# Optimization experiments

Hardware: AMD Instinct MI355X
Metric: run time of the kernel (lower is better)

The kernel has to match this reference:

```python
import math
import jax, jax.numpy as jnp
from jax import lax
import numpy as np

D_MODEL = 1024
BATCH = 8
SEQ = 2048
DEPTH = 2
DEC_BATCH = 128
DEC_SEQ = 8
PAST_LEN = 16384

MIX_W = D_MODEL // 2
N_BRANCH = 4
RET_HEADS = 4
RET_DK = MIX_W // RET_HEADS
RET_DV = MIX_W // RET_HEADS
RET_CHUNK = 64
ROPE_BASE = 10000.0
SSD_HEADDIM = 64
SSD_HEADS = MIX_W // SSD_HEADDIM
SSD_GROUPS = 2
SSD_HPG = SSD_HEADS // SSD_GROUPS
SSD_STATE = 128
SSD_CONV = 4
SSD_CHUNK = 64
SSD_CONV_DIM = MIX_W + 2 * SSD_GROUPS * SSD_STATE
HG_HEADS = 4
HG_DK = MIX_W // HG_HEADS
HG_DV = MIX_W // HG_HEADS
HG_CHUNK = 64
S5_GROUP = 16
S5_GROUPS = MIX_W // S5_GROUP
S5_STATE = 64
D_FF = 4 * D_MODEL
GATE_COLS = N_BRANCH * D_MODEL
IN_COLS = 4 * MIX_W + (MIX_W + SSD_CONV_DIM + SSD_HEADS) + 4 * MIX_W + MIX_W + GATE_COLS
EPS = 1e-6


def _rmsnorm(x, g):
    xf = x.astype(jnp.float32)
    y = xf * lax.rsqrt(jnp.mean(xf * xf, axis=-1, keepdims=True) + EPS)
    return (y * g.astype(jnp.float32)).astype(x.dtype)


def _head_groupnorm(o, g):
    mu = jnp.mean(o, axis=-1, keepdims=True)
    var = jnp.mean(jnp.square(o - mu), axis=-1, keepdims=True)
    return (o - mu) * lax.rsqrt(var + EPS) * g.astype(jnp.float32)


def _chunk_len(L, c):
    return c if L % c == 0 else L


def _to_chunks(a, c):
    B, L = a.shape[:2]
    return jnp.moveaxis(a.reshape((B, L // c, c) + a.shape[2:]), 1, 0)


def _from_chunks(a):
    a = jnp.moveaxis(a, 0, 1)
    return a.reshape((a.shape[0], a.shape[1] * a.shape[2]) + a.shape[3:])


def _masked_exp(mask, seg):
    return jnp.where(mask, jnp.exp(jnp.where(mask, seg, 0.0)), 0.0)


def _rope(x, pos):
    half = x.shape[-1] // 2
    inv = ROPE_BASE ** (-jnp.arange(half, dtype=jnp.float32) / half)
    ang = pos.astype(jnp.float32)[:, None] * inv[None, :]
    cos = jnp.cos(ang)[None, :, None, :]
    sin = jnp.sin(ang)[None, :, None, :]
    x1, x2 = x[..., :half], x[..., half:]
    return jnp.concatenate([x1 * cos - x2 * sin, x1 * sin + x2 * cos], axis=-1)


def _retention(q, k, v, pos, s0):
    L = q.shape[1]
    c = _chunk_len(L, RET_CHUNK)
    q = _rope(q, pos)
    k = _rope(k, pos) * (RET_DK ** -0.5)
    log_g = jnp.log(1.0 - 2.0 ** (-5.0 - jnp.arange(RET_HEADS, dtype=jnp.float32)))
    idx = jnp.arange(c, dtype=jnp.float32)
    diff = idx[:, None] - idx[None, :]
    dmat = jnp.where(diff >= 0, jnp.exp(log_g[:, None, None] * jnp.maximum(diff, 0.0)), 0.0)
    q_dec = jnp.exp(log_g[None, :] * (idx[:, None] + 1.0))
    k_dec = jnp.exp(log_g[None, :] * (c - 1.0 - idx[:, None]))
    chunk_dec = jnp.exp(log_g * c)

    def step(S, blk):
        qc, kc, vc = blk
        att = jnp.einsum('bihd,bjhd->bhij', qc, kc) * dmat
        o = jnp.einsum('bhij,bjhe->bihe', att, vc)
        o = o + jnp.einsum('bihd,bhde->bihe', qc * q_dec[None, :, :, None], S)
        S = S * chunk_dec[None, :, None, None] + jnp.einsum('bjhd,bjhe->bhde', kc * k_dec[None, :, :, None], vc)
        return S, o

    S, o = lax.scan(step, s0, (_to_chunks(q, c), _to_chunks(k, c), _to_chunks(v, c)))
    return _from_chunks(o), S


def _causal_conv(xbc, buf, w, b):
    L = xbc.shape[1]
    full = jnp.concatenate([buf, xbc], axis=1)
    w = w.astype(jnp.float32)
    out = b.astype(jnp.float32) + full[:, 0:L] * w[0]
    for j in range(1, SSD_CONV):
        out = out + full[:, j:j + L] * w[j]
    return jax.nn.silu(out), full[:, -(SSD_CONV - 1):]


def _ssd(x, dt_raw, bm, cm, s0, a_log, dt_bias, d_skip):
    L = x.shape[1]
    c = _chunk_len(L, SSD_CHUNK)
    A = -jnp.exp(a_log.astype(jnp.float32))
    dt = jax.nn.softplus(dt_raw + dt_bias.astype(jnp.float32))
    dA = dt * A
    xdt = x * dt[..., None]
    mask = jnp.tril(jnp.ones((c, c), dtype=bool))

    def step(S, blk):
        xdtc, dAc, bc, cc = blk
        cum = jnp.cumsum(dAc, axis=1)
        cum_t = jnp.moveaxis(cum, 1, -1)
        seg = cum_t[..., :, None] - cum_t[..., None, :]
        lmat = _masked_exp(mask, seg)
        cb = jnp.einsum('bign,bjgn->bgij', cc, bc)
        y = jnp.einsum('bgrij,bjgrp->bigrp', cb[:, :, None] * lmat, xdtc)
        y = y + jnp.einsum('bign,bgrpn->bigrp', cc, S) * jnp.exp(cum)[..., None]
        decay_end = jnp.exp(cum[:, -1:] - cum)
        S = S * jnp.exp(cum[:, -1])[..., None, None] + jnp.einsum('bjgn,bjgrp->bgrpn', bc, xdtc * decay_end[..., None])
        return S, y

    S, y = lax.scan(step, s0, tuple(_to_chunks(a, c) for a in (xdt, dA, bm, cm)))
    y = _from_chunks(y) + x * d_skip.astype(jnp.float32)[..., None]
    return y, S


def _hgrn2(q, f_logit, i, lb, s0):
    L = q.shape[1]
    c = _chunk_len(L, HG_CHUNK)
    q = jax.nn.silu(q)
    f = lb + (1.0 - lb) * jax.nn.sigmoid(f_logit)
    log_f = jnp.log(f)
    k = (1.0 - lb) * jax.nn.sigmoid(-f_logit)
    mask = jnp.tril(jnp.ones((c, c), dtype=bool))[:, :, None, None]

    def step(S, blk):
        qc, kc, ic, lfc = blk
        G = jnp.cumsum(lfc, axis=1)
        seg = G[:, :, None] - G[:, None, :]
        dec = _masked_exp(mask, seg)
        att = jnp.einsum('bijhd,bjhd->bhij', qc[:, :, None] * dec, kc)
        o = jnp.einsum('bhij,bjhe->bihe', att, ic)
        o = o + jnp.einsum('bihd,bhde->bihe', qc * jnp.exp(G), S)
        g_last = G[:, -1]
        S = S * jnp.exp(g_last)[..., None] + jnp.einsum('bjhd,bjhe->bhde', kc * jnp.exp(g_last[:, None] - G), ic)
        return S, o

    S, o = lax.scan(step, s0, tuple(_to_chunks(a, c) for a in (q, k, i, log_f)))
    return _from_chunks(o), S


def _cmul(ar, ai, br, bi):
    return ar * br - ai * bi, ar * bi + ai * br


def _s5_combine(e1, e2):
    a1r, a1i, b1r, b1i = e1
    a2r, a2i, b2r, b2i = e2
    ar, ai = _cmul(a2r, a2i, a1r, a1i)
    br, bi = _cmul(a2r, a2i, b1r, b1i)
    return ar, ai, br + b2r, bi + b2i


def _s5(u, h0_re, h0_im, a_re, a_im, b_re, b_im, c_re, c_im, d, log_dt, w_glu):
    B, L = u.shape[:2]
    a_re, a_im, b_re, b_im, c_re, c_im, d, log_dt = (t.astype(jnp.float32) for t in (a_re, a_im, b_re, b_im, c_re, c_im, d, log_dt))
    dt = jnp.exp(log_dt)[:, None]
    mag = jnp.exp(dt * a_re)
    ab_re, ab_im = mag * jnp.cos(dt * a_im), mag * jnp.sin(dt * a_im)
    den = a_re * a_re + a_im * a_im
    n_re, n_im = ab_re - 1.0, ab_im
    f_re = (n_re * a_re + n_im * a_im) / den
    f_im = (n_im * a_re - n_re * a_im) / den
    bb_re = f_re[..., None] * b_re - f_im[..., None] * b_im
    bb_im = f_re[..., None] * b_im + f_im[..., None] * b_re
    bu_re = jnp.einsum('blgm,gpm->blgp', u, bb_re)
    bu_im = jnp.einsum('blgm,gpm->blgp', u, bb_im)
    i_re, i_im = _cmul(ab_re, ab_im, h0_re, h0_im)
    bu_re = bu_re.at[:, 0].add(i_re)
    bu_im = bu_im.at[:, 0].add(i_im)
    a_re_t = jnp.broadcast_to(ab_re, bu_re.shape)
    a_im_t = jnp.broadcast_to(ab_im, bu_im.shape)
    _, _, h_re, h_im = lax.associative_scan(_s5_combine, (a_re_t, a_im_t, bu_re, bu_im), axis=1)
    y = jnp.einsum('gmp,blgp->blgm', c_re, h_re) - jnp.einsum('gmp,blgp->blgm', c_im, h_im) + d * u
    z = jax.nn.gelu(y.reshape(B, L, MIX_W))
    out = z * jax.nn.sigmoid(jnp.matmul(z, w_glu.astype(jnp.float32)))
    return out, h_re[:, -1], h_im[:, -1]


def _layer(x, st, p, lb, pos):
    B, L, _ = x.shape
    h = _rmsnorm(x, p['g_pre_mix'])
    proj = jnp.matmul(h, p['w_in']).astype(jnp.float32)
    sizes = (MIX_W,) * 4 + (MIX_W, SSD_CONV_DIM, SSD_HEADS) + (MIX_W,) * 4 + (MIX_W, GATE_COLS)
    (rq, rk, rv, rg, sz, sxbc, sdt, hq, hf, hi, hg, su, gl) = jnp.split(proj, np.cumsum(sizes)[:-1].tolist(), axis=-1)

    def heads(a, n):
        return a.reshape(B, L, n, a.shape[-1] // n)

    o_ret, s_ret = _retention(heads(rq, RET_HEADS), heads(rk, RET_HEADS), heads(rv, RET_HEADS), pos, st['ret'])
    o_ret = _head_groupnorm(o_ret, p['ret_gn']).reshape(B, L, MIX_W) * jax.nn.silu(rg)

    xbc, conv_new = _causal_conv(sxbc, st['conv'], p['ssd_conv_w'], p['ssd_conv_b'])
    xs, bm, cm = jnp.split(xbc, [MIX_W, MIX_W + SSD_GROUPS * SSD_STATE], axis=-1)
    grp = (SSD_GROUPS, SSD_HPG)
    y, s_ssd = _ssd(xs.reshape(B, L, SSD_GROUPS, SSD_HPG, SSD_HEADDIM), sdt.reshape(B, L, SSD_GROUPS, SSD_HPG),
                    bm.reshape(B, L, SSD_GROUPS, SSD_STATE), cm.reshape(B, L, SSD_GROUPS, SSD_STATE),
                    st['ssd'].reshape(B, SSD_GROUPS, SSD_HPG, SSD_HEADDIM, SSD_STATE),
                    p['ssd_a_log'].reshape(grp), p['ssd_dt_bias'].reshape(grp), p['ssd_d'].reshape(grp))
    y = y.reshape(B, L, MIX_W) * jax.nn.silu(sz)
    o_ssd = _rmsnorm(y.reshape(B, L, SSD_GROUPS, MIX_W // SSD_GROUPS), p['ssd_norm'].reshape(SSD_GROUPS, MIX_W // SSD_GROUPS)).reshape(B, L, MIX_W)
    s_ssd = s_ssd.reshape(B, SSD_HEADS, SSD_HEADDIM, SSD_STATE)

    o_hg, s_hg = _hgrn2(heads(hq, HG_HEADS), heads(hf, HG_HEADS), heads(hi, HG_HEADS), lb.reshape(HG_HEADS, HG_DK), st['hgrn'])
    o_hg = _rmsnorm(o_hg, p['hg_norm']).reshape(B, L, MIX_W) * jax.nn.sigmoid(hg)

# ... rest of the reference not shown
```

## Files before the change

kernel.hip:

```cpp
#include <hip/hip_runtime.h>
#include <hip/hip_cooperative_groups.h>
#include <cstdio>
#include <cstdint>
namespace cg = cooperative_groups;

#ifndef SINGLE_LAUNCH
#define SINGLE_LAUNCH 1
#endif
#ifndef ONLY
#define ONLY -1
#endif
#define EN(k) (ONLY < 0 || ONLY == (k))

typedef unsigned short u16;
using bf16x8 = __attribute__((ext_vector_type(8))) short;
using bf16x4 = __attribute__((ext_vector_type(4))) short;
using f32x4  = __attribute__((ext_vector_type(4))) float;
typedef unsigned u32x4 __attribute__((ext_vector_type(4)));
#define DI __device__ __forceinline__
#define MFMA16(a, b, c) __builtin_amdgcn_mfma_f32_16x16x32_bf16((a), (b), (c), 0, 0, 0)

constexpr int MTOK = 17408;
constexpr int MPR  = 16384;
constexpr int DM   = 1024;
// ... 503 lines not shown
    int tidv = threadIdx.x;
    asm volatile("" : "+v"(tidv));
    const int tid = tidv, lane = tid & 63, w = tid >> 6, r16 = lane & 15, quad = lane >> 4, lt = tid >> 4, lc = tid & 15;

    *(uint4*)(Raw + lt * 128 + lc * 8) = r0;
    *(uint4*)(Raw + 2048 + lt * 128 + lc * 8) = r1;
    *(uint4*)(Raw + 4096 + lt * 128 + lc * 8) = r2;
    if (MODE == 1) { if (lc < 2) Raw[6144 + lt * 2 + lc] = (u16)rdt; }
    const uint4 gc0 = g0;
    __syncthreads();
    if (ch + 1 < ch_end) load_raw(ch + 1);

    if (MODE == 0) {
      const int which = tid >> 7, pr = tid & 63, th = (tid >> 6) & 1;
      if (which == 1 || !light) {
        const u16* R = Raw + which * 2048;
        float sn, cs;
        sincos_red((float)(pos0 + t0 + th * 8) * rinv, sn, cs);
#pragma unroll
        for (int x = 0; x < 8; ++x) {
          const int t = th * 8 + x;
          float x1 = bf2f(R[t * 128 + pr]);
          float x2 = bf2f(R[t * 128 + pr + 64]);
          float y1 = x1 * cs - x2 * sn, y2 = x1 * sn + x2 * cs;
          if (which) {
            y1 *= 0.08838834764831845f; y2 *= 0.08838834764831845f;
            Ka[t * QS + pr] = f2bf(y1); Ka[t * QS + pr + 64] = f2bf(y2);
            float kd = __expf(lg * (float)(nvalid - 1 - t));
            KuT[pr * TS + t] = f2bf(y1 * kd);
            KuT[(pr + 64) * TS + t] = f2bf(y2 * kd);
          } else {
            Qa[t * QS + pr] = f2bf(y1); Qa[t * QS + pr + 64] = f2bf(y2);
          }
          float ncs = cs * rcD - sn * rsD;
          sn = sn * rcD + cs * rsD; cs = ncs;
        }
      }
      if (tid < 16) cdec[tid] = lg * (float)(tid + 1);
      sscale = __expf(lg * (float)nvalid);
    } else if (MODE == 2) {
      const int d = tid & 127, th = tid >> 7;
      float cl[8], kk[8], qv[8];
      float c = 0.f;
#pragma unroll
      for (int x = 0; x < 8; ++x) {
        const int t = th * 8 + x;
        kk[x] = 0.f; qv[x] = 0.f;
        if (t < nvalid) {
          float z = bf2f(Raw[2048 + t * 128 + d]);
          float sg = sigmoidf_(z);
          float f = lbv + (1.f - lbv) * sg;
          c += __logf(f);
          kk[x] = (1.f - lbv) * (1.f - sg);
          if (!light) qv[x] = siluf_(bf2f(Raw[t * 128 + d]));
        }
        cl[x] = c;
      }
      tot[th * 128 + d] = c;
      __syncthreads();
      const float c_lo = tot[d];
      const float c_all = c_lo + tot[128 + d];
      const float off = th ? c_lo : 0.f;
#pragma unroll
      for (int x = 0; x < 8; ++x) {
        const int t = th * 8 + x;
        const float ct = off + cl[x];
        if (!light) {
          Qa[t * QS + d] = f2bf(qv[x] * __expf(ct));
          Ka[t * QS + d] = f2bf(kk[x] * __expf(-ct));
        }
        KuT[d * TS + t] = f2bf(kk[x] * __expf(c_all - ct));
      }
      if (th == 0) { rsc[d] = __expf(c_all); hg_tot += c_all; }
    } else {
      if (tid < 32) {
        const int hl = tid >> 4, t = tid & 15;
        float dtv = 0.f, c = 0.f;
        if (t < nvalid) {
          dtv = softplusf_(bf2f(Raw[6144 + t * 2 + hl]) + dt_bias);
          c = dtv * dt_A;
        }
#pragma unroll
        for (int o = 1; o < 16; o <<= 1) {
          float v = __shfl_up(c, o, 16);
          if (t >= o) c += v;
        }
        cdec[hl * 16 + t] = c;
        dtl[hl * 16 + t] = dtv;
        if (t == 15) { clast[hl] = c; segacc[hl] += c; }
      }
      __syncthreads();
#pragma unroll
      for (int k = 0; k < 2; ++k) {
        const int ci = tid + 256 * k;
        if (ci < 256 || (ci < 384 && !light)) {
          const int hl = (ci < 128) ? (ci >> 6) : 0;
          const float cl = clast[hl];
          const u16* R = Raw + ((ci < 128) ? ci : ((ci < 256) ? (2048 + (ci - 128)) : (4096 + (ci - 256))));
#pragma unroll 4
          for (int t = 0; t < 16; ++t) {
            float v = 0.f;
            if (t < nvalid) {
              float raw = bf2f(R[t * 128]);
              float o = cb[k] + cprev[k][0] * cw[k][0] + cprev[k][1] * cw[k][1] + cprev[k][2] * cw[k][2] + raw * cw[k][3];
              cprev[k][0] = cprev[k][1]; cprev[k][1] = cprev[k][2]; cprev[k][2] = raw;
              v = siluf_(o);
            }
            if (ci < 128) {
              float dtv = dtl[hl * 16 + t];
              if (!light) { Xc[t * 128 + ci] = f2bf(v); VaT[ci * TS + t] = f2bf(v * dtv); }
              VuT[ci * TS + t] = f2bf(v * dtv * __expf(cl - cdec[hl * 16 + t]));
            } else if (ci < 256) {
              u16 a = f2bf(v);
              if (!light) Ka[t * QS + (ci - 128)] = a;
              KuT[(ci - 128) * TS + t] = a;
            } else {
              Qa[t * QS + (ci - 256)] = f2bf(v);
            }
          }
        }
      }
    }
    if (MODE != 1) {
      const int e = tid & 127, th = tid >> 7;
#pragma unroll
      for (int x = 0; x < 4; ++x) {
        const int t = th * 8 + 2 * x;
        unsigned lo = Raw[4096 + t * 128 + e], hi = Raw[4096 + (t + 1) * 128 + e];
        *(unsigned*)(VaT + e * TS + t) = lo | (hi << 16);
      }
    }
    __syncthreads();

    {
      const float* cd = cdec + ((MODE == 1) ? (w >> 1) * 16 : 0);
      bf16x8 attA;
      float rr[4];
      bf16x8 qf[4];
      if (!light) {
        f32x4 at = f32x4{0.f, 0.f, 0.f, 0.f};
#pragma unroll
        for (int s = 0; s < 4; ++s) {
          bf16x8 a = *(const bf16x8*)(Ka + r16 * QS + s * 32 + quad * 8);
          bf16x8 b = *(const bf16x8*)(Qa + r16 * QS + s * 32 + quad * 8);
          at = MFMA16(a, b, at);
        }
        float ci_ = (MODE != 2) ? cd[r16] : 0.f;
        float vv[4];
#pragma unroll
        for (int jj = 0; jj < 4; ++jj) {
          int j = quad * 4 + jj;
          float v = at[jj];
          if (MODE != 2) v *= __expf(fminf(ci_ - cd[j], 0.f));
          vv[jj] = (j <= r16) ? v : 0.f;
        }
        unsigned a01 = pack2(vv[0], vv[1]), a23 = pack2(vv[2], vv[3]);
        attA = __builtin_bit_cast(bf16x8, (u32x4){a01, a23, 0u, 0u});
#pragma unroll
        for (int jj = 0; jj < 4; ++jj) rr[jj] = (MODE != 2) ? __expf(cd[quad * 4 + jj]) : 1.f;
#pragma unroll
        for (int s = 0; s < 4; ++s) {
          bf16x4 lo = *(const bf16x4*)(Qa + r16 * QS + s * 32 + quad * 4);
          bf16x4 hi = *(const bf16x4*)(Qa + r16 * QS + s * 32 + 16 + quad * 4);
          qf[s] = bf16x8{lo[0], lo[1], lo[2], lo[3], hi[0], hi[1], hi[2], hi[3]};
        }
      }
      __syncthreads();
      if (!light) {
#pragma unroll
        for (int u = 0; u < NE; ++u) {
          const int e0 = (w * NE + u) * 16;
          bf16x4 v4 = *(const bf16x4*)(VaT + (e0 + r16) * TS + quad * 4);
          bf16x8 vb = bf16x8{v4[0], v4[1], v4[2], v4[3], 0, 0, 0, 0};
          f32x4 o1 = MFMA16(attA, vb, (f32x4{0.f, 0.f, 0.f, 0.f}));
          f32x4 o2 = f32x4{0.f, 0.f, 0.f, 0.f};
#pragma unroll
          for (int s = 0; s < 4; ++s) {
            u32x4 sp = {pack2(S[2 * s][u][0], S[2 * s][u][1]), pack2(S[2 * s][u][2], S[2 * s][u][3]),
                        pack2(S[2 * s + 1][u][0], S[2 * s + 1][u][1]), pack2(S[2 * s + 1][u][2], S[2 * s + 1][u][3])};
            o2 = MFMA16(qf[s], __builtin_bit_cast(bf16x8, sp), o2);
          }
#pragma unroll
          for (int jj = 0; jj < 4; ++jj) Of[(quad * 4 + jj) * OFS + e0 + r16] = o1[jj] + rr[jj] * o2[jj];
        }
      }
      float hs = 1.f;
      if (MODE == 0) hs = sscale;
      if (MODE == 1) hs = __expf(clast[w >> 1]);
#pragma unroll
      for (int u = 0; u < NE; ++u) {
        const int e0 = (w * NE + u) * 16;
        bf16x4 v4 = *(const bf16x4*)(VuT + (e0 + r16) * TS + quad * 4);
        bf16x8 vb = bf16x8{v4[0], v4[1], v4[2], v4[3], 0, 0, 0, 0};
#pragma unroll
        for (int t = 0; t < 8; ++t) {
          bf16x4 k4 = *(const bf16x4*)(KuT + (t * 16 + r16) * TS + quad * 4);
          bf16x8 ka = bf16x8{k4[0], k4[1], k4[2], k4[3], 0, 0, 0, 0};
          f32x4 sv = S[t][u];
          if (MODE == 2) {
            f32x4 r4 = *(const f32x4*)(rsc + t * 16 + quad * 4);
            sv[0] *= r4[0]; sv[1] *= r4[1]; sv[2] *= r4[2]; sv[3] *= r4[3];
          } else {
            sv[0] *= hs; sv[1] *= hs; sv[2] *= hs; sv[3] *= hs;
          }
          S[t][u] = MFMA16(ka, vb, sv);
        }
      }
    }
    __syncthreads();

    if (!light) {
      const int i = tid >> 4, eg = tid & 15;
      const int grow = row0 + t0 + i;
      unsigned gw[4] = {gc0.x, gc0.y, gc0.z, gc0.w};
      if (MODE == 0 || MODE == 2) {
        float o[8];
#pragma unroll
        for (int x = 0; x < 8; ++x) o[x] = Of[i * OFS + eg * 8 + x];
        float s1 = 0.f;
        float mu = 0.f;
        if (MODE == 0) {
#pragma unroll
          for (int x = 0; x < 8; ++x) s1 += o[x];
          mu = sum16(s1) * (1.f / 128.f);
        }
        float s2 = 0.f;
#pragma unroll
        for (int x = 0; x < 8; ++x) { o[x] -= mu; s2 += o[x] * o[x]; }
        float r = rsqrtf(sum16(s2) * (1.f / 128.f) + EPS);
        if (i < nvalid) {
          const float* gain = (MODE == 0) ? (p.in[13] + (l * 4 + sub) * 128 + eg * 8) : (p.in[21] + l * 128 + eg * 8);
          float res[8];
#pragma unroll
          for (int x = 0; x < 8; ++x) {
            float g = bf2f((u16)((x & 1) ? (gw[x >> 1] >> 16) : (gw[x >> 1] & 0xffff)));
            float gate = (MODE == 0) ? siluf_(g) : sigmoidf_(g);
            res[x] = o[x] * r * gain[x] * gate;
          }
          uint4 ov = make_uint4(pack2(res[0], res[1]), pack2(res[2], res[3]), pack2(res[4], res[5]), pack2(res[6], res[7]));
          const int ocol = ((MODE == 0) ? 0 : 1024) + sub * 128 + eg * 8;
          *(uint4*)(p.obuf + (size_t)grow * OLD + ocol) = ov;
        }
      } else {
        float y[8];
        const int chb = eg * 8;
        const float Dh = p.in[18][l * 8 + sub * 2 + (chb >> 6)];
        float s2 = 0.f;
#pragma unroll
        for (int x = 0; x < 8; ++x) {
          float g = bf2f((u16)((x & 1) ? (gw[x >> 1] >> 16) : (gw[x >> 1] & 0xffff)));
          float v = Of[i * OFS + chb + x] + bf2f(Xc[i * 128 + chb + x]) * Dh;
          v *= siluf_(g);
          y[x] = v; s2 += v * v;
        }
        s2 = sum16(s2);
        if (i < nvalid) {
          if (eg == 0) p.ssq[(size_t)grow * 4 + sub] = s2;
          uint4 ov = make_uint4(pack2(y[0], y[1]), pack2(y[2], y[3]), pack2(y[4], y[5]), pack2(y[6], y[7]));
          *(uint4*)(p.obuf + (size_t)grow * OLD + 512 + sub * 128 + chb) = ov;
        }
      }
    }
    __syncthreads();
  }

  if (light) {
    uint2* sl = (uint2*)(p.slocal + (size_t)(cid * (p.nseg - 1) + seg) * 16384) + tid;
#pragma unroll
    for (int t = 0; t < 8; ++t)
#pragma unroll
      for (int u = 0; u < NE; ++u)
        sl[(t * NE + u) * 256] = make_uint2(pack2(S[t][u][0], S[t][u][1]), pack2(S[t][u][2], S[t][u][3]));
    float* sd = p.segdec + (size_t)(cid * 7 + seg) * 128;
    if (MODE == 1) { if (tid < 2) sd[tid] = segacc[tid]; }
    if (MODE == 2) { if (tid < 128) sd[tid] = hg_tot; }
  } else if (last_seg) {
    asm volatile("" : "+v"(sbase));
#pragma unroll
    for (int t = 0; t < 8; ++t)
#pragma unroll
      for (int u = 0; u < NE; ++u) {
        if (MODE == 1) {
          *(f32x4*)(sout + sbase + u * 2048 + t * 16) = S[t][u];
        } else {
#pragma unroll
          for (int jj = 0; jj < 4; ++jj) sout[sbase + t * 2048 + jj * 128 + u * 16] = S[t][u][jj];
        }
      }
    if (MODE == 1) {
      float* co = p.out + (prompt ? p.o_conv_p : p.o_conv_s) + ((size_t)l * NB + bidx) * 3 * 1024;
#pragma unroll
      for (int k = 0; k < 2; ++k) {
        const int ci = tid + 256 * k;
        if (ci < 128 || (ci < 384 && pair == 0)) {
#pragma unroll
          for (int j = 0; j < 3; ++j) co[j * 1024 + ccidx[k]] = cprev[k][j];
        }
      }
    }
  }
}

__device__ void run_s5(const Params& p, int l, int seq, int gq, int seg, int pass, char* smem) {
  const int tid = tidq(), lane = tid & 63, w = tid >> 6;
  const int g = gq * 4 + w;
  const bool prompt = seq < 8;
  const int bidx = prompt ? seq : seq - 8;
  const int NB = prompt ? 8 : 128;
  const int row0 = prompt ? seq * 2048 : MPR + (seq - 8) * 8;
  const int sps = prompt ? p.cps * 2 : 1;
  const int sc_begin = prompt ? seg * sps : 0;
  const int sc_end = sc_begin + sps;
  const bool light = prompt && (pass == 1);
  const bool last_seg = !prompt || (seg == p.nseg - 1);
  float* base = (float*)(smem + w * 13568);
  float* hre = base;
  float* him = base + 544;
  float* cre = base + 1088;
  float* cim = base + 2176;
  float* ub = base + 3264;
  const int lg_ = l * 32 + g;
  if (!light) {
#pragma unroll
    for (int m = 0; m < 16; ++m) {
      cre[m * 68 + lane] = p.in[26][((size_t)lg_ * 16 + m) * 64 + lane];
      cim[m * 68 + lane] = p.in[27][((size_t)lg_ * 16 + m) * 64 + lane];
    }
  }
  const float dt = __expf(p.in[29][lg_]);
  const float are = p.in[22][lg_ * 64 + lane], aim = p.in[23][lg_ * 64 + lane];
  const float th = dt * aim;
  float sn, cs; sincos_red(th, sn, cs);
  float shalf, chalf; sincos_red(0.5f * th, shalf, chalf);
  const float em1 = expm1f(dt * are);
  const float mag = em1 + 1.f;
  const float abr = mag * cs, abi = mag * sn;
  const float nre = em1 * cs - 2.f * shalf * shalf, nim = abi;
  const float den = are * are + aim * aim;
  const float fre = (nre * are + nim * aim) / den, fim = (nim * are - nre * aim) / den;
  float bbr[16], bbi[16];
#pragma unroll
  for (int m = 0; m < 16; ++m) {
    float br = p.in[24][((size_t)lg_ * 64 + lane) * 16 + m], bi = p.in[25][((size_t)lg_ * 64 + lane) * 16 + m];
    bbr[m] = fre * br - fim * bi;
    bbi[m] = fre * bi + fim * br;
  }
  float hr = 0.f, hi = 0.f;
  if (!prompt) {
    hr = p.in[6][((size_t)(l * 128 + bidx) * 32 + g) * 64 + lane];
    hi = p.in[7][((size_t)(l * 128 + bidx) * 32 + g) * 64 + lane];
  } else if (pass == 2 && seg > 0) {
    const float len = (float)(sps * 8);
    const float pm = __expf(len * dt * are);
    float ps, pc; sincos_red(len * th, ps, pc);
    const float pr_ = pm * pc, pi_ = pm * ps;
    for (int r = 0; r < seg; ++r) {
      const float* hl = p.hlocal + ((size_t)((seq * 32 + g) * 7 + r)) * 128;
      float lr_ = hl[lane], li_ = hl[64 + lane];
      float nr = pr_ * hr - pi_ * hi + lr_;
      float ni = pr_ * hi + pi_ * hr + li_;
      hr = nr; hi = ni;
    }
  }
  const int oi = lane & 7, mg = lane >> 3, m0 = mg * 2;
  const float dm0 = p.in[28][lg_ * 16 + m0], dm1 = p.in[28][lg_ * 16 + m0 + 1];
  const int ti = lane >> 3, cp = lane & 7;
  const u16* ubase = p.pbuf + (size_t)(row0 + ti) * NP + C_SU + g * 16 + cp * 2;
  unsigned nxt = *(const unsigned*)(ubase + (size_t)sc_begin * 8 * NP);
  for (int sc = sc_begin; sc < sc_end; ++sc) {
    unsigned cur = nxt;
    if (sc + 1 < sc_end) nxt = *(const unsigned*)(ubase + (size_t)(sc + 1) * 8 * NP);
    ub[ti * 16 + cp * 2] = bf2f((u16)(cur & 0xffff));
    ub[ti * 16 + cp * 2 + 1] = bf2f((u16)(cur >> 16));
    __syncthreads();
#pragma unroll
    for (int i = 0; i < 8; ++i) {
      float bur = 0.f, bui = 0.f;
#pragma unroll
      for (int m4 = 0; m4 < 4; ++m4) {
        f32x4 u4 = *(const f32x4*)(ub + i * 16 + m4 * 4);
#pragma unroll
        for (int x = 0; x < 4; ++x) { bur += bbr[m4 * 4 + x] * u4[x]; bui += bbi[m4 * 4 + x] * u4[x]; }
      }
      float nr = abr * hr - abi * hi + bur;
      float ni = abr * hi + abi * hr + bui;
      hr = nr; hi = ni;
      if (!light) { hre[i * 68 + lane] = hr; him[i * 68 + lane] = hi; }
    }
    __syncthreads();
    if (!light) {
      float y0 = 0.f, y1 = 0.f;
#pragma unroll
      for (int p4 = 0; p4 < 16; ++p4) {
        f32x4 h4r = *(const f32x4*)(hre + oi * 68 + p4 * 4);
        f32x4 h4i = *(const f32x4*)(him + oi * 68 + p4 * 4);
        f32x4 c0r = *(const f32x4*)(cre + m0 * 68 + p4 * 4);
        f32x4 c0i = *(const f32x4*)(cim + m0 * 68 + p4 * 4);
        f32x4 c1r = *(const f32x4*)(cre + (m0 + 1) * 68 + p4 * 4);
        f32x4 c1i = *(const f32x4*)(cim + (m0 + 1) * 68 + p4 * 4);
#pragma unroll
        for (int x = 0; x < 4; ++x) {
          y0 += c0r[x] * h4r[x] - c0i[x] * h4i[x];
          y1 += c1r[x] * h4r[x] - c1i[x] * h4i[x];
        }
      }
      y0 += dm0 * ub[oi * 16 + m0];
      y1 += dm1 * ub[oi * 16 + m0 + 1];
      *(unsigned*)(p.zs5 + (size_t)(row0 + sc * 8 + oi) * ZLD + g * 16 + m0) = pack2(gelu_tanh(y0), gelu_tanh(y1));
      __syncthreads();
    }
  }
  if (light) {
    float* hl = p.hlocal + ((size_t)((seq * 32 + g) * 7 + seg)) * 128;
    hl[lane] = hr; hl[64 + lane] = hi;
  } else if (last_seg) {
    p.out[(prompt ? p.o_s5r_p : p.o_s5r_s) + ((size_t)(l * NB + bidx) * 32 + g) * 64 + lane] = hr;
    p.out[(prompt ? p.o_s5i_p : p.o_s5i_s) + ((size_t)(l * NB + bidx) * 32 + g) * 64 + lane] = hi;
  }
}

__device__ void phase_mixers(const Params& p, int l, int pass, char* smem, int visit) {
  int* s_item = (int*)(smem + 65536);
  unsigned* cnt = p.counters + l * 64 + (pass - 1) * 32 + visit * 16;
  const int nseg = p.nseg;
  const int ns1 = nseg - 1;
  const int n_chain = (pass == 1) ? 96 * ns1 : 96 * nseg;
  const int n_s5 = (pass == 1) ? 64 * ns1 : 64 * nseg;
  const int n_items = n_chain + n_s5 + ((pass == 1) ? 128 * 20 : 0);
  for (;;) {
    if (tidq() == 0) *s_item = (int)atomicAdd(cnt, 1u);
    __syncthreads();
    const int item = *s_item;
    __syncthreads();
    if (item >= n_items) break;
    int mode, seq, sub, seg = 0;
    const int per = (pass == 1) ? ns1 : nseg;
    if (item < n_chain) {
      const int c = item / per; seg = item % per;
      const int kind = c >> 5, r = c & 31;
      seq = r >> 2; sub = r & 3;
      mode = (kind == 0) ? 1 : ((kind == 1) ? 2 : 0);
    } else if (item < n_chain + n_s5) {
      const int k = item - n_chain;
      const int c = k / per; seg = k % per;
      mode = 3; seq = c >> 3; sub = c & 7;
    } else {
      int k = item - n_chain - n_s5; int b = k / 20; sub = k % 20; seq = 8 + b;
      if (sub < 4) mode = 1;
      else if (sub < 8) { mode = 0; sub -= 4; }
      else if (sub < 12) { mode = 2; sub -= 8; }
      else { mode = 3; sub -= 12; }
    }
    const int ps = (seq >= 8) ? 2 : pass;
    if (mode == 0) { if (EN(2) || ONLY == 20) run_chain<0>(p, l, seq, sub, seg, ps, smem); }
    else if (mode == 1) { if (EN(2) || ONLY == 21) run_chain<1>(p, l, seq, sub, seg, ps, smem); }
    else if (mode == 2) { if (EN(2) || ONLY == 22) run_chain<2>(p, l, seq, sub, seg, ps, smem); }
    else { if (EN(2) || ONLY == 23) run_s5(p, l, seq, sub, seg, ps, smem); }
    __syncthreads();
  }
}

DI bool tile_at(int i, int T, int& t) {
  const int bpx = gridDim.x >> 3;
  t = ((blockIdx.x & 7) + 8 * i) * bpx + (blockIdx.x >> 3);
  return t < T;
}
DI void tile_mn(int t, int nN, int& m0, int& n0) {
  const int per = 8 * nN;
  const int grp = t / per, r = t - grp * per;
  m0 = (grp * 8 + (r & 7)) * 128;
  n0 = (r >> 3) * 128;
}

__device__ void run_phase(const Params& p, int ph, char* smem, int visit) {
  constexpr int NMT = MTOK / 128;
  if (ph == 0) {
    if (EN(9)) phase_convert(p, smem);
    if (EN(0)) phase_rownorm(p, true, nullptr, nullptr, p.in[8], p.hb);
    return;
  }
  if (ph == NPHASE - 1) {
    if (EN(10)) phase_rownorm(p, false, p.tbuf, p.in[11] + 1 * DM, nullptr, nullptr);
    return;
  }
  const int l = (ph <= 9) ? 0 : 1, s0_ = (ph <= 9) ? ph : ph - 10;
  const int s = (s0_ <= 2) ? s0_ : s0_ - 1;
  switch (s) {
    case 0:
      if (!EN(0)) break;
      phase_rownorm(p, false, p.tbuf, p.in[11] + (l - 1) * DM, p.in[8] + l * DM, p.hb);
      break;
    case 1: if (EN(1)) {
      constexpr int NN = NP / 128;
      int t, m0, n0;
      for (int i = 0; tile_at(i, NMT * NN, t); ++i) {
        tile_mn(t, NN, m0, n0);
        gemm_tile<EPI_BF16>(p.hb, HLD, p.wt_in + (size_t)l * NIN * WLD1, WLD1, DM, m0, n0, p.pbuf, NP, nullptr, 0, smem);
      }
    } break;
    case 2: if (EN(2) || (ONLY >= 20 && ONLY <= 23)) phase_mixers(p, l, (s0_ == 2) ? 1 : 2, smem, visit); break;
    case 3: if (EN(3)) {
      constexpr int NG = 32, NGLU = 4;
      {
        const int lane = tidq() & 63, w = tidq() >> 6;
        for (int row = blockIdx.x * 4 + w; row < MTOK; row += gridDim.x * 4) {
          const float4 sq = *(const float4*)(p.ssq + (size_t)row * 4);
          const float ms = (lane < 32) ? (sq.x + sq.y) : (sq.z + sq.w);
          const float r = rsqrtf(ms * (1.f / 256.f) + EPS);
          u16* ptr = p.obuf + (size_t)row * OLD + 512 + lane * 8;
          uint4 v = *(const uint4*)ptr;
          const float* gn = p.in[19] + l * 512 + lane * 8;
          unsigned vw[4] = {v.x, v.y, v.z, v.w};
          unsigned ow[4];
#pragma unroll
          for (int x = 0; x < 4; ++x)
            ow[x] = pack2(bf2f((u16)(vw[x] & 0xffff)) * r * gn[2 * x], bf2f((u16)(vw[x] >> 16)) * r * gn[2 * x + 1]);
          *(uint4*)ptr = make_uint4(ow[0], ow[1], ow[2], ow[3]);
        }
      }
      int t, m0, n0;
      for (int i = 0; tile_at(i, NMT * (NG + NGLU), t); ++i) {
        if (t < NMT * NG) {
          tile_mn(t, NG, m0, n0);
          gemm_tile<EPI_SIG>(p.hb, HLD, p.wt_in + ((size_t)l * NIN + NP) * WLD1, WLD1, DM, m0, n0, p.pbuf, 4096, nullptr, 0, smem);
        } else {
          tile_mn(t - NMT * NG, NGLU, m0, n0);
          gemm_tile<EPI_GLU>(p.zs5, ZLD, p.wt_glu + (size_t)l * 512 * WLD5, WLD5, 512, m0, n0,
                             p.obuf + 1536, OLD, p.zs5, ZLD, smem);
        }
      }
    } break;
    case 4:
      if (EN(4)) {
        int t, m0, n0;
        for (int i = 0; tile_at(i, NMT * 8, t); ++i) { tile_mn(t, 8, m0, n0); merge_tile(p, l, m0, n0, smem); }
      }
      break;
    case 5:
      if (EN(5)) {
        int t, m0, n0;
        for (int i = 0; tile_at(i, NMT * 8, t); ++i) {
          tile_mn(t, 8, m0, n0);
          gemm_tile<EPI_F32>(p.hb, HLD, p.wt_out + (size_t)l * DM * WLD1, WLD1, DM, m0, n0, p.tbuf, DM, nullptr, 0, smem);
        }
      }
      break;
    case 6:
      if (EN(6)) phase_rownorm(p, false, p.tbuf, p.in[9] + l * DM, p.in[10] + l * DM, p.hb);
      break;
    case 7:
      if (EN(7)) {
        int t, m0, n0;
        for (int i = 0; tile_at(i, NMT * 32, t); ++i) {
          tile_mn(t, 32, m0, n0);
          gemm_tile<EPI_RELU2>(p.hb, HLD, p.wt_ff1 + (size_t)l * DFF * WLD1, WLD1, DM, m0, n0, p.pbuf, ULD, nullptr, 0, smem);
        }
      }
      break;
    case 8:
      if (EN(8)) {
        int t, m0, n0;
        for (int i = 0; tile_at(i, NMT * 8, t); ++i) {
          tile_mn(t, 8, m0, n0);
          gemm_tile<EPI_F32>(p.pbuf, ULD, p.wt_ff2 + (size_t)l * DM * WLD4, WLD4, DFF, m0, n0, p.tbuf, DM, nullptr, 0, smem);
        }
      }
      break;
  }
}

#ifndef DUP_S
#define DUP_S -1
#endif
#define XB_TMO      128
#define XB_XCNT(j)  (256  + 64 * (j))
#define XB_XSUB(j)  (1280 + 64 * (j))
#define XB_XGEN(j)  (2304 + 64 * (j))
#define XB_TOP      3328
#define XB_TOPGEN   3392
#define XCD_BAR_WORDS 3456
#define XB_SPIN_CAP (1u << 22)
#define LAS __attribute__((address_space(3)))
DI unsigned xb_ld(unsigned* p)              { return __hip_atomic_load(p, __ATOMIC_RELAXED, __HIP_MEMORY_SCOPE_AGENT); }
DI unsigned xb_add(unsigned* p, unsigned v) { return __hip_atomic_fetch_add(p, v, __ATOMIC_RELAXED, __HIP_MEMORY_SCOPE_AGENT); }
DI unsigned xb_xcc_id() { return (unsigned)__builtin_amdgcn_s_getreg((3 << 11) | 20) & 0xFu; }
#define XB_SPIN(cond, bar) do { unsigned _sp = 0; while (cond) { __builtin_amdgcn_s_sleep(1); \
    if ((++_sp & 255u) == 0u) { if (xb_ld(&(bar)[XB_TMO])) break; if (_sp > XB_SPIN_CAP) { atomicAdd(&(bar)[XB_TMO], 1u); break; } } } } while (0)
struct XcdBarrier { unsigned* bar; unsigned x; volatile LAS unsigned* st; };
DI XcdBarrier xcd_barrier_post(unsigned* bar, volatile LAS unsigned* st) {
  XcdBarrier b; b.bar = bar; b.x = xb_xcc_id(); b.st = st;
  if (threadIdx.x == 0) (void)xb_add(&bar[XB_XCNT(b.x)], 1u);
  return b;
}
DI void xcd_barrier_complete(unsigned* bar, unsigned x, unsigned& nloc, unsigned& nx) {
  const unsigned G = gridDim.x * gridDim.y * gridDim.z;
  unsigned sum, cnt, mine, sp = 0u;
  for (;;) {
    sum = 0u; cnt = 0u; mine = 0u;
#pragma unroll
    for (unsigned j = 0; j < 16; ++j) { const unsigned c = xb_ld(&bar[XB_XCNT(j)]); sum += c; cnt += (c > 0u) ? 1u : 0u; mine = (j == x) ? c : mine; }
    if (sum == G) break;
    __builtin_amdgcn_s_sleep(1);
    if ((++sp & 255u) == 0u) { if (xb_ld(&bar[XB_TMO])) break; if (sp > XB_SPIN_CAP) { atomicAdd(&bar[XB_TMO], 1u); break; } }
  }
  nloc = mine > 0u ? mine : 1u; nx = cnt > 0u ? cnt : 1u;
}
DI void xcd_barrier(const XcdBarrier& b) {
  asm volatile("s_waitcnt vmcnt(0)" ::: "memory");
  __syncthreads();
  if (threadIdx.x == 0) {
    unsigned* bar = b.bar;
    __builtin_amdgcn_s_waitcnt(0);
    unsigned nloc = b.st[0], nx = b.st[1];
    if (nloc == 0u) { xcd_barrier_complete(bar, b.x, nloc, nx); b.st[0] = nloc; b.st[1] = nx; }
    const unsigned old = xb_add(&bar[XB_XSUB(b.x)], 1u);
    const unsigned gen = old / nloc;
    if (old + 1u == (gen + 1u) * nloc) {
      __builtin_amdgcn_fence(__ATOMIC_RELEASE, "agent");
      asm volatile("s_waitcnt vmcnt(0)" ::: "memory");
      const unsigned og = xb_add(&bar[XB_TOP], 1u);
      const unsigned tg = og / nx;
      if (og + 1u == (tg + 1u) * nx) xb_add(&bar[XB_TOPGEN], 1u);
      else XB_SPIN(xb_ld(&bar[XB_TOPGEN]) == tg, bar);
      __builtin_amdgcn_fence(__ATOMIC_ACQUIRE, "agent");
      xb_add(&bar[XB_XGEN(b.x)], 1u);
      asm volatile("s_waitcnt vmcnt(0)" ::: "memory");
    } else {
      XB_SPIN(xb_ld(&bar[XB_XGEN(b.x)]) == gen, bar);
      __builtin_amdgcn_fence(__ATOMIC_ACQUIRE, "agent");
      asm volatile("s_waitcnt vmcnt(0)" ::: "memory");
    }
  }
  __syncthreads();
}

__global__ void __launch_bounds__(256, 2) mega_kernel(Params p, int ph_lo, int ph_hi) {
  __shared__ __attribute__((aligned(16))) char smem[65536 + 32];
  volatile LAS unsigned* st = (volatile LAS unsigned*)(&smem[65536 + 16]);
  if (threadIdx.x == 0) { st[0] = 0u; st[1] = 0u; }
  __syncthreads();
  const XcdBarrier xb = xcd_barrier_post(p.bar, st);
  for (int ph = ph_lo; ph < ph_hi; ++ph) {
    if (ph > ph_lo) {
      if (ph == ph_lo + 1) cg::this_grid().sync();
      else xcd_barrier(xb);
    }
    const int reps = (DUP_S >= 0 && ph == DUP_S) ? 2 : 1;
    for (int r = 0; r < reps; ++r) {
      if (r) xcd_barrier(xb);
#ifdef VAR_NOSTORE
      if (tidq() == 0) *(volatile int*)(smem + 65536 + 8) = r;
      __syncthreads();
#endif
      run_phase(p, ph, smem, r);
    }
  }
}

extern "C" void kernel_launch(void* const* d_in, const int* in_sizes, int n_in, void* d_out, int out_size,
                              void* d_ws, size_t ws_size, hipStream_t stream) {
  Params p{};
  for (int i = 0; i < 35; ++i) p.in[i] = (const float*)d_in[i];
  p.out = (float*)d_out;
  char* ws = (char*)d_ws;
  size_t off = 0;
  auto take = [&](size_t bytes) { char* r = ws + off; off += (bytes + 255) & ~(size_t)255; return r; };
  p.wt_in  = (u16*)take((size_t)2 * NIN * WLD1 * 2);
  p.wt_ff1 = (u16*)take((size_t)2 * DFF * WLD1 * 2);
  p.wt_ff2 = (u16*)take((size_t)2 * DM * WLD4 * 2);
  p.wt_br  = (u16*)take((size_t)2 * 4 * DM * WLD5 * 2);
  p.wt_out = (u16*)take((size_t)2 * DM * WLD1 * 2);
  p.wt_glu = (u16*)take((size_t)2 * 512 * WLD5 * 2);
  p.hb     = (u16*)take((size_t)MTOK * HLD * 2);
  p.pbuf   = (u16*)take((size_t)MTOK * NP * 2);
  p.obuf   = (u16*)take((size_t)MTOK * OLD * 2);
  p.zs5    = (u16*)take((size_t)MTOK * ZLD * 2);
  p.counters = (unsigned*)take(4096);
  p.bar = (unsigned*)take(16384);
  p.ssq = (float*)take((size_t)MTOK * 4 * 4);
  p.segdec = (float*)take((size_t)96 * 7 * 128 * 4);
  p.hlocal = (float*)take((size_t)8 * 32 * 7 * 128 * 4);
  p.nseg = 8;
  if (off + (size_t)96 * 7 * 32768 > ws_size) p.nseg = 4;
  p.cps = 128 / p.nseg;
  p.slocal = (u16*)take((size_t)96 * (p.nseg - 1) * 32768);
  p.tbuf = (float*)(p.pbuf + (size_t)MTOK * ULD);
  if (off > ws_size) { fprintf(stderr, "workspace too small: need %zu have %zu\n", off, ws_size); return; }
  size_t o = (size_t)MTOK * DM;
  p.o_ret_p = o;  o += (size_t)2 * 8 * 65536;
  p.o_ret_s = o;  o += (size_t)2 * 128 * 65536;
  p.o_ssd_p = o;  o += (size_t)2 * 8 * 65536;
  p.o_ssd_s = o;  o += (size_t)2 * 128 * 65536;
  p.o_conv_p = o; o += (size_t)2 * 8 * 3 * 1024;
  p.o_conv_s = o; o += (size_t)2 * 128 * 3 * 1024;
  p.o_hg_p = o;   o += (size_t)2 * 8 * 65536;
  p.o_hg_s = o;   o += (size_t)2 * 128 * 65536;
  p.o_s5r_p = o;  o += (size_t)2 * 8 * 2048;
  p.o_s5r_s = o;  o += (size_t)2 * 128 * 2048;
  p.o_s5i_p = o;  o += (size_t)2 * 8 * 2048;
  p.o_s5i_s = o;  o += (size_t)2 * 128 * 2048;

  static int grid_blocks = 0;
  if (!grid_blocks) {
    int dev = 0, cus = 0, per_cu = 0;
    hipGetDevice(&dev);
    hipDeviceGetAttribute(&cus, hipDeviceAttributeMultiprocessorCount, dev);
    hipOccupancyMaxActiveBlocksPerMultiprocessor(&per_cu, mega_kernel, 256, 0);
    if (per_cu > 2) per_cu = 2;
    if (per_cu < 1) per_cu = 1;
    grid_blocks = cus * per_cu;
  }
  hipMemsetAsync(p.counters, 0, 4096 + 16384, stream);
#if SINGLE_LAUNCH
  int lo = 0, hi = NPHASE;
  void* args[] = {&p, &lo, &hi};
  hipError_t e = hipLaunchCooperativeKernel((void*)mega_kernel, dim3(grid_blocks), dim3(256), args, 0, stream);
  if (e != hipSuccess) fprintf(stderr, "cooperative launch failed: %s (grid %d)\n", hipGetErrorString(e), grid_blocks);
#else
  for (int ph = 0; ph < NPHASE; ++ph)
    hipLaunchKernelGGL(mega_kernel, dim3(grid_blocks), dim3(256), 0, stream, p, ph, ph + 1);
#endif
}
```

Measured before the change: 4.382 ms.

## Rewrite S5 scan as chunked MFMA form with 16-step chunks

The S5 associative scan per channel group moves from a per-lane sequential recurrence with scalar FMA input and output projections to a chunked form. B·u and C·h are computed with bf16 16x16x32 MFMAs, and a 4-step local scan is combined across lane quads using precomputed powers of A. Chunks grow from 8 to 16 timesteps and shared-memory use per wave shrinks, while H and the C/B operands are rounded to bf16, which adds precision risk. The first inter-phase grid sync is also replaced by the custom XCD barrier.

```diff
diff --git a/kernel.hip b/kernel.hip
--- a/kernel.hip
+++ b/kernel.hip
@@ -829,120 +829,188 @@
 }
 
 __device__ void run_s5(const Params& p, int l, int seq, int gq, int seg, int pass, char* smem) {
-  const int tid = tidq(), lane = tid & 63, w = tid >> 6;
+  const int tid = tidq(), lane = tid & 63, w = tid >> 6, r16 = lane & 15, quad = lane >> 4;
   const int g = gq * 4 + w;
   const bool prompt = seq < 8;
   const int bidx = prompt ? seq : seq - 8;
   const int NB = prompt ? 8 : 128;
   const int row0 = prompt ? seq * 2048 : MPR + (seq - 8) * 8;
-  const int sps = prompt ? p.cps * 2 : 1;
-  const int sc_begin = prompt ? seg * sps : 0;
-  const int sc_end = sc_begin + sps;
+  const int nch = prompt ? p.cps : 1;
+  const int ch_begin = prompt ? seg * nch : 0;
+  const int ch_end = ch_begin + nch;
+  const int nvalid = prompt ? 16 : 8;
   const bool light = prompt && (pass == 1);
   const bool last_seg = !prompt || (seg == p.nseg - 1);
-  float* base = (float*)(smem + w * 13568);
-  float* hre = base;
-  float* him = base + 544;
-  float* cre = base + 1088;
-  float* cim = base + 2176;
-  float* ub = base + 3264;
+  char* wb = smem + w * 5120;
+  u16* Hs = (u16*)wb;
+  u16* Us = (u16*)(wb + 4352);
   const int lg_ = l * 32 + g;
+
+  const float dt = __expf(p.in[29][lg_]);
+  float Ar[4][4], Ai[4][4];
+  float fre[4], fim[4];
+  float dtare[4], thv[4];
+#pragma unroll
+  for (int i = 0; i < 4; ++i) {
+    const int pi = i * 16 + r16;
+    const float are = p.in[22][lg_ * 64 + pi], aim = p.in[23][lg_ * 64 + pi];
+    const float th = dt * aim;
+    float sn, cs; sincos_red(th, sn, cs);
+    float shalf, chalf; sincos_red(0.5f * th, shalf, chalf);
+    const float em1 = expm1f(dt * are);
+    const float mag = em1 + 1.f;
+    const float abr = mag * cs, abi = mag * sn;
+    const float nre = em1 * cs - 2.f * shalf * shalf, nim = abi;
+    const float den = are * are + aim * aim;
+    fre[i] = (nre * are + nim * aim) / den; fim[i] = (nim * are - nre * aim) / den;
+    dtare[i] = dt * are; thv[i] = th;
+    Ar[0][i] = abr; Ai[0][i] = abi;
+    Ar[1][i] = abr * abr - abi * abi; Ai[1][i] = 2.f * abr * abi;
+    Ar[2][i] = Ar[1][i] * abr - Ai[1][i] * abi; Ai[2][i] = Ar[1][i] * abi + Ai[1][i] * abr;
+    Ar[3][i] = Ar[1][i] * Ar[1][i] - Ai[1][i] * Ai[1][i]; Ai[3][i] = 2.f * Ar[1][i] * Ai[1][i];
+  }
+  bf16x8 Bop[8];
+#pragma unroll
+  for (int nt = 0; nt < 8; ++nt) {
+    const int i = nt & 3;
+    u32x4 pk = {0u, 0u, 0u, 0u};
+    if (quad < 2) {
+      const size_t bo = ((size_t)lg_ * 64 + i * 16 + r16) * 16 + quad * 8;
+      const float4 br0 = *(const float4*)(p.in[24] + bo), br1 = *(const float4*)(p.in[24] + bo + 4);
+      const float4 bi0 = *(const float4*)(p.in[25] + bo), bi1 = *(const float4*)(p.in[25] + bo + 4);
+      const float brv[8] = {br0.x, br0.y, br0.z, br0.w, br1.x, br1.y, br1.z, br1.w};
+      const float biv[8] = {bi0.x, bi0.y, bi0.z, bi0.w, bi1.x, bi1.y, bi1.z, bi1.w};
+      float v[8];
+#pragma unroll
+      for (int j = 0; j < 8; ++j)
+        v[j] = (nt < 4) ? (fre[i] * brv[j] - fim[i] * biv[j]) : (fre[i] * biv[j] + fim[i] * brv[j]);
+      pk = u32x4{pack2(v[0], v[1]), pack2(v[2], v[3]), pack2(v[4], v[5]), pack2(v[6], v[7])};
+    }
+    Bop[nt] = __builtin_bit_cast(bf16x8, pk);
+  }
+  bf16x8 Cop[4];
+  float Dm[4] = {0.f, 0.f, 0.f, 0.f};
   if (!light) {
 #pragma unroll
-    for (int m = 0; m < 16; ++m) {
-      cre[m * 68 + lane] = p.in[26][((size_t)lg_ * 16 + m) * 64 + lane];
-      cim[m * 68 + lane] = p.in[27][((size_t)lg_ * 16 + m) * 64 + lane];
-    }
-  }
-  const float dt = __expf(p.in[29][lg_]);
-  const float are = p.in[22][lg_ * 64 + lane], aim = p.in[23][lg_ * 64 + lane];
-  const float th = dt * aim;
-  float sn, cs; sincos_red(th, sn, cs);
-  float shalf, chalf; sincos_red(0.5f * th, shalf, chalf);
-  const float em1 = expm1f(dt * are);
-  const float mag = em1 + 1.f;
-  const float abr = mag * cs, abi = mag * sn;
-  const float nre = em1 * cs - 2.f * shalf * shalf, nim = abi;
-  const float den = are * are + aim * aim;
-  const float fre = (nre * are + nim * aim) / den, fim = (nim * are - nre * aim) / den;
-  float bbr[16], bbi[16];
-#pragma unroll
-  for (int m = 0; m < 16; ++m) {
-    float br = p.in[24][((size_t)lg_ * 64 + lane) * 16 + m], bi = p.in[25][((size_t)lg_ * 64 + lane) * 16 + m];
-    bbr[m] = fre * br - fim * bi;
-    bbi[m] = fre * bi + fim * br;
-  }
-  float hr = 0.f, hi = 0.f;
+    for (int s = 0; s < 4; ++s) {
+      const int n0 = 32 * s + quad * 8;
+      const float* src = ((n0 >= 64) ? p.in[27] : p.in[26]) + ((size_t)lg_ * 16 + r16) * 64 + (n0 & 63);
+      const float sg = (n0 >= 64) ? -1.f : 1.f;
+      const float4 c0 = *(const float4*)src, c1 = *(const float4*)(src + 4);
+      Cop[s] = __builtin_bit_cast(bf16x8, (u32x4{pack2(sg * c0.x, sg * c0.y), pack2(sg * c0.z, sg * c0.w),
+                                                 pack2(sg * c1.x, sg * c1.y), pack2(sg * c1.z, sg * c1.w)}));
+    }
+#pragma unroll
+    for (int jj = 0; jj < 4; ++jj) Dm[jj] = p.in[28][lg_ * 16 + quad * 4 + jj];
+  }
+  float hr[4], hi[4];
+#pragma unroll
+  for (int i = 0; i < 4; ++i) { hr[i] = 0.f; hi[i] = 0.f; }
   if (!prompt) {
-    hr = p.in[6][((size_t)(l * 128 + bidx) * 32 + g) * 64 + lane];
-    hi = p.in[7][((size_t)(l * 128 + bidx) * 32 + g) * 64 + lane];
+#pragma unroll
+    for (int i = 0; i < 4; ++i) {
+      hr[i] = p.in[6][((size_t)(l * 128 + bidx) * 32 + g) * 64 + i * 16 + r16];
+      hi[i] = p.in[7][((size_t)(l * 128 + bidx) * 32 + g) * 64 + i * 16 + r16];
+    }
   } else if (pass == 2 && seg > 0) {
-    const float len = (float)(sps * 8);
-    const float pm = __expf(len * dt * are);
-    float ps, pc; sincos_red(len * th, ps, pc);
-    const float pr_ = pm * pc, pi_ = pm * ps;
-    for (int r = 0; r < seg; ++r) {
-      const float* hl = p.hlocal + ((size_t)((seq * 32 + g) * 7 + r)) * 128;
-      float lr_ = hl[lane], li_ = hl[64 + lane];
-      float nr = pr_ * hr - pi_ * hi + lr_;
-      float ni = pr_ * hi + pi_ * hr + li_;
-      hr = nr; hi = ni;
-    }
-  }
-  const int oi = lane & 7, mg = lane >> 3, m0 = mg * 2;
-  const float dm0 = p.in[28][lg_ * 16 + m0], dm1 = p.in[28][lg_ * 16 + m0 + 1];
-  const int ti = lane >> 3, cp = lane & 7;
-  const u16* ubase = p.pbuf + (size_t)(row0 + ti) * NP + C_SU + g * 16 + cp * 2;
-  unsigned nxt = *(const unsigned*)(ubase + (size_t)sc_begin * 8 * NP);
-  for (int sc = sc_begin; sc < sc_end; ++sc) {
-    unsigned cur = nxt;
-    if (sc + 1 < sc_end) nxt = *(const unsigned*)(ubase + (size_t)(sc + 1) * 8 * NP);
-    ub[ti * 16 + cp * 2] = bf2f((u16)(cur & 0xffff));
-    ub[ti * 16 + cp * 2 + 1] = bf2f((u16)(cur >> 16));
+    const float len = (float)(nch * 16);
+#pragma unroll
+    for (int i = 0; i < 4; ++i) {
+      const float pm = __expf(len * dtare[i]);
+      float ps, pc; sincos_red(len * thv[i], ps, pc);
+      const float pr_ = pm * pc, pi_ = pm * ps;
+      for (int r = 0; r < seg; ++r) {
+        const float* hl = p.hlocal + ((size_t)((seq * 32 + g) * 7 + r)) * 128;
+        const float lr_ = hl[i * 16 + r16], li_ = hl[64 + i * 16 + r16];
+        const float nr = pr_ * hr[i] - pi_ * hi[i] + lr_;
+        const float ni = pr_ * hi[i] + pi_ * hr[i] + li_;
+        hr[i] = nr; hi[i] = ni;
+      }
+    }
+  }
+  const int ut = lane >> 1, uh = lane & 1;
+  const u16* ubase = p.pbuf + (size_t)(row0 + ut) * NP + C_SU + g * 16 + uh * 8;
+  const uint4 z4 = make_uint4(0, 0, 0, 0);
+  uint4 nxt = z4;
+  if (lane < 32 && ut < nvalid) nxt = *(const uint4*)(ubase + (size_t)ch_begin * 16 * NP);
+  for (int ch = ch_begin; ch < ch_end; ++ch) {
+    const uint4 cur = nxt;
+    nxt = z4;
+    if (ch + 1 < ch_end && lane < 32) nxt = *(const uint4*)(ubase + (size_t)(ch + 1) * 16 * NP);
+    if (lane < 32) *(uint4*)(Us + ut * 16 + uh * 8) = cur;
     __syncthreads();
-#pragma unroll
-    for (int i = 0; i < 8; ++i) {
-      float bur = 0.f, bui = 0.f;
-#pragma unroll
-      for (int m4 = 0; m4 < 4; ++m4) {
-        f32x4 u4 = *(const f32x4*)(ub + i * 16 + m4 * 4);
-#pragma unroll
-        for (int x = 0; x < 4; ++x) { bur += bbr[m4 * 4 + x] * u4[x]; bui += bbi[m4 * 4 + x] * u4[x]; }
-      }
-      float nr = abr * hr - abi * hi + bur;
-      float ni = abr * hi + abi * hr + bui;
-      hr = nr; hi = ni;
-      if (!light) { hre[i * 68 + lane] = hr; him[i * 68 + lane] = hi; }
+    bf16x8 Uop = bf16x8{0, 0, 0, 0, 0, 0, 0, 0};
+    if (quad < 2) Uop = *(const bf16x8*)(Us + r16 * 16 + quad * 8);
+    f32x4 bu[8];
+#pragma unroll
+    for (int nt = 0; nt < 8; ++nt) bu[nt] = MFMA16(Uop, Bop[nt], (f32x4{0.f, 0.f, 0.f, 0.f}));
+    float Er[4], Ei[4];
+#pragma unroll
+    for (int i = 0; i < 4; ++i) {
+      float xr = 0.f, xi = 0.f;
+#pragma unroll
+      for (int jj = 0; jj < 4; ++jj) {
+        const float nr = Ar[0][i] * xr - Ai[0][i] * xi + bu[i][jj];
+        const float ni = Ar[0][i] * xi + Ai[0][i] * xr + bu[4 + i][jj];
+        xr = nr; xi = ni;
+        bu[i][jj] = xr; bu[4 + i][jj] = xi;
+      }
+      Er[i] = xr; Ei[i] = xi;
+    }
+    float cr[4], ci[4];
+#pragma unroll
+    for (int i = 0; i < 4; ++i) { cr[i] = hr[i]; ci[i] = hi[i]; }
+#pragma unroll
+    for (int k = 0; k < 4; ++k) {
+#pragma unroll
+      for (int i = 0; i < 4; ++i) {
+        const float er = __shfl(Er[i], r16 + 16 * k), ei = __shfl(Ei[i], r16 + 16 * k);
+        const float nr = Ar[3][i] * hr[i] - Ai[3][i] * hi[i] + er;
+        const float ni = Ar[3][i] * hi[i] + Ai[3][i] * hr[i] + ei;
+        if (k * 4 < nvalid) { hr[i] = nr; hi[i] = ni; }
+        if (k < quad) { cr[i] = nr; ci[i] = ni; }
+      }
+    }
+    if (!light) {
+#pragma unroll
+      for (int i = 0; i < 4; ++i)
+#pragma unroll
+        for (int jj = 0; jj < 4; ++jj) {
+          const float vr = bu[i][jj] + Ar[jj][i] * cr[i] - Ai[jj][i] * ci[i];
+          const float vi = bu[4 + i][jj] + Ar[jj][i] * ci[i] + Ai[jj][i] * cr[i];
+          Hs[(quad * 4 + jj) * 136 + i * 16 + r16] = f2bf(vr);
+          Hs[(quad * 4 + jj) * 136 + 64 + i * 16 + r16] = f2bf(vi);
+        }
+      __syncthreads();
+      f32x4 ya = f32x4{0.f, 0.f, 0.f, 0.f};
+#pragma unroll
+      for (int s = 0; s < 4; ++s) {
+        const bf16x8 bh = *(const bf16x8*)(Hs + r16 * 136 + s * 32 + quad * 8);
+        ya = MFMA16(Cop[s], bh, ya);
+      }
+      const uint2 uu = *(const uint2*)(Us + r16 * 16 + quad * 4);
+      const float u0 = bf2f((u16)(uu.x & 0xffff)), u1 = bf2f((u16)(uu.x >> 16));
+      const float u2 = bf2f((u16)(uu.y & 0xffff)), u3 = bf2f((u16)(uu.y >> 16));
+      const float z0 = gelu_tanh(ya[0] + Dm[0] * u0), z1 = gelu_tanh(ya[1] + Dm[1] * u1);
+      const float z2 = gelu_tanh(ya[2] + Dm[2] * u2), z3 = gelu_tanh(ya[3] + Dm[3] * u3);
+      if (r16 < nvalid)
+        *(uint2*)(p.zs5 + (size_t)(row0 + ch * 16 + r16) * ZLD + g * 16 + quad * 4) = make_uint2(pack2(z0, z1), pack2(z2, z3));
     }
     __syncthreads();
-    if (!light) {
-      float y0 = 0.f, y1 = 0.f;
-#pragma unroll
-      for (int p4 = 0; p4 < 16; ++p4) {
-        f32x4 h4r = *(const f32x4*)(hre + oi * 68 + p4 * 4);
-        f32x4 h4i = *(const f32x4*)(him + oi * 68 + p4 * 4);
-        f32x4 c0r = *(const f32x4*)(cre + m0 * 68 + p4 * 4);
-        f32x4 c0i = *(const f32x4*)(cim + m0 * 68 + p4 * 4);
-        f32x4 c1r = *(const f32x4*)(cre + (m0 + 1) * 68 + p4 * 4);
-        f32x4 c1i = *(const f32x4*)(cim + (m0 + 1) * 68 + p4 * 4);
-#pragma unroll
-        for (int x = 0; x < 4; ++x) {
-          y0 += c0r[x] * h4r[x] - c0i[x] * h4i[x];
-          y1 += c1r[x] * h4r[x] - c1i[x] * h4i[x];
-        }
-      }
-      y0 += dm0 * ub[oi * 16 + m0];
-      y1 += dm1 * ub[oi * 16 + m0 + 1];
-      *(unsigned*)(p.zs5 + (size_t)(row0 + sc * 8 + oi) * ZLD + g * 16 + m0) = pack2(gelu_tanh(y0), gelu_tanh(y1));
-      __syncthreads();
-    }
   }
   if (light) {
-    float* hl = p.hlocal + ((size_t)((seq * 32 + g) * 7 + seg)) * 128;
-    hl[lane] = hr; hl[64 + lane] = hi;
+    if (quad == 0) {
+      float* hl = p.hlocal + ((size_t)((seq * 32 + g) * 7 + seg)) * 128;
+#pragma unroll
+      for (int i = 0; i < 4; ++i) { hl[i * 16 + r16] = hr[i]; hl[64 + i * 16 + r16] = hi[i]; }
+    }
   } else if (last_seg) {
-    p.out[(prompt ? p.o_s5r_p : p.o_s5r_s) + ((size_t)(l * NB + bidx) * 32 + g) * 64 + lane] = hr;
-    p.out[(prompt ? p.o_s5i_p : p.o_s5i_s) + ((size_t)(l * NB + bidx) * 32 + g) * 64 + lane] = hi;
+    if (quad == 0) {
+      float* o_r = p.out + (prompt ? p.o_s5r_p : p.o_s5r_s) + ((size_t)(l * NB + bidx) * 32 + g) * 64;
+      float* o_i = p.out + (prompt ? p.o_s5i_p : p.o_s5i_s) + ((size_t)(l * NB + bidx) * 32 + g) * 64;
+#pragma unroll
+      for (int i = 0; i < 4; ++i) { o_r[i * 16 + r16] = hr[i]; o_i[i * 16 + r16] = hi[i]; }
+    }
   }
 }
 
@@ -1168,10 +1236,8 @@
   __syncthreads();
   const XcdBarrier xb = xcd_barrier_post(p.bar, st);
   for (int ph = ph_lo; ph < ph_hi; ++ph) {
-    if (ph > ph_lo) {
-      if (ph == ph_lo + 1) cg::this_grid().sync();
-      else xcd_barrier(xb);
-    }
+    if (ph > ph_lo) xcd_barrier(xb);
+    if (ph_hi < 0) cg::this_grid().sync();
     const int reps = (DUP_S >= 0 && ph == DUP_S) ? 2 : 1;
     for (int r = 0; r < reps; ++r) {
       if (r) xcd_barrier(xb);
```

New measurement: 4.123 ms. 5.9% less time.
